# Kernel optimization log

Measured on AMD Instinct MI355X. Metric: run time of the kernel, lower is better.

The kernel has to match this reference:

```python
import jax, jax.numpy as jnp
from jax import lax

D_MODEL = 2048
BATCH = 2
SEQ = 16384
DEPTH = 2

GRID_W = 64
CTX_LEN = 256
HEAD_DIM = 128
HALF_DIM = HEAD_DIM // 2
AXIS_FREQS = HEAD_DIM // 4
ROPE_THETA = 10000.0
N_HEADS_A = 8
N_KV_A = 2
N_HEADS_B = 8
N_KV_B = 2
G_A = N_HEADS_A // N_KV_A
G_B = N_HEADS_B // N_KV_B
Q_BLOCK = 128
WINDOW = 128
BAND = Q_BLOCK + 2 * WINDOW
ATTN_SCALE = HEAD_DIM ** -0.5
NEG_INF = -1e30
Q_W = (N_HEADS_A + N_HEADS_B) * HEAD_DIM
KV_A_W = N_KV_A * HEAD_DIM
KV_B_W = N_KV_B * HEAD_DIM
KV_W = 2 * KV_A_W + 2 * KV_B_W
ATTN_WIDTH = Q_W
EVEN_IN = Q_W + KV_W + ATTN_WIDTH
POOL_WIDTH = D_MODEL
POOL_SIZES = (2, 4, 8, 16)
N_POOL_GROUPS = len(POOL_SIZES)
POOL_GROUP = POOL_WIDTH // N_POOL_GROUPS
ODD_IN = 2 * POOL_WIDTH
EPS = 1e-6
N_EVEN = (DEPTH + 1) // 2
N_ODD = DEPTH // 2


def _rmsnorm(x, g):
    xf = x.astype(jnp.float32)
    y = xf * lax.rsqrt(jnp.mean(xf * xf, axis=-1, keepdims=True) + EPS)
    return (y * g.astype(jnp.float32)).astype(x.dtype)


def _modulation(cvec, w, b):
    m = jax.nn.silu(cvec) @ w + b
    m = m[..., None, :]
    return m[..., :D_MODEL], m[..., D_MODEL:2 * D_MODEL], m[..., 2 * D_MODEL:]


def _axial_rope(rows):
    row = jnp.broadcast_to(jnp.arange(rows)[:, None], (rows, GRID_W)).reshape(-1).astype(jnp.float32)
    col = jnp.broadcast_to(jnp.arange(GRID_W)[None, :], (rows, GRID_W)).reshape(-1).astype(jnp.float32)
    inv = ROPE_THETA ** (-jnp.arange(AXIS_FREQS, dtype=jnp.float32) / AXIS_FREQS)
    ang = jnp.concatenate([row[:, None] * inv, col[:, None] * inv], axis=-1)
    return jnp.cos(ang), jnp.sin(ang)


def _rope(x, cos, sin):
    shape = (cos.shape[0],) + (1,) * (x.ndim - 3) + (cos.shape[1],)
    cos = cos.reshape(shape)
    sin = sin.reshape(shape)
    xf = x.astype(jnp.float32)
    x1, x2 = xf[..., :HALF_DIM], xf[..., HALF_DIM:]
    return jnp.concatenate([x1 * cos - x2 * sin, x2 * cos + x1 * sin], axis=-1).astype(x.dtype)


def _split_kv(kv):
    B, L = kv.shape[:2]
    kA = kv[..., :KV_A_W].reshape(B, L, N_KV_A, HEAD_DIM)
    vA = kv[..., KV_A_W:2 * KV_A_W].reshape(B, L, N_KV_A, HEAD_DIM)
    kB = kv[..., 2 * KV_A_W:2 * KV_A_W + KV_B_W].reshape(B, L, N_KV_B, HEAD_DIM)
    vB = kv[..., 2 * KV_A_W + KV_B_W:].reshape(B, L, N_KV_B, HEAD_DIM)
    return kA, vA, kB, vB


def _split_q(q):
    B, L = q.shape[:2]
    q = q.reshape(B, L, N_HEADS_A + N_HEADS_B, HEAD_DIM)
    qA = q[:, :, :N_HEADS_A].reshape(B, L, N_KV_A, G_A, HEAD_DIM)
    qB = q[:, :, N_HEADS_A:].reshape(B, L, N_KV_B, G_B, HEAD_DIM)
    return qA, qB


def _dense_attention(q, k, v):
    B, L = q.shape[:2]
    nb = L // Q_BLOCK

    def block(n):
        qb = lax.dynamic_slice_in_dim(q, n * Q_BLOCK, Q_BLOCK, axis=1)
        s = jnp.einsum('bqkgd,bskd->bkgqs', qb, k).astype(jnp.float32) * ATTN_SCALE
        p = jax.nn.softmax(s, axis=-1).astype(v.dtype)
        return jnp.einsum('bkgqs,bskd->bqkgd', p, v)

    o = lax.map(block, jnp.arange(nb))
    return jnp.moveaxis(o, 0, 1).reshape(B, L, -1)


def _window_attention(q, k, v, kc, vc, sink):
    B, L, KV, G, _ = q.shape
    C = kc.shape[1]
    nb = L // Q_BLOCK
    pad = ((0, 0), (WINDOW, WINDOW), (0, 0), (0, 0))
    kp = jnp.pad(k, pad)
    vp = jnp.pad(v, pad)
    sink_l = sink.astype(jnp.float32).reshape(1, KV, G, 1, 1)

    def block(n):
        start = n * Q_BLOCK
        qb = lax.dynamic_slice_in_dim(q, start, Q_BLOCK, axis=1)
        kb = lax.dynamic_slice_in_dim(kp, start, BAND, axis=1)
        vb = lax.dynamic_slice_in_dim(vp, start, BAND, axis=1)
        qpos = start + jnp.arange(Q_BLOCK)
        kpos = start - WINDOW + jnp.arange(BAND)
        valid = (jnp.abs(kpos[None, :] - qpos[:, None]) <= WINDOW) & (kpos >= 0)[None, :] & (kpos < L)[None, :]
        s_band = jnp.einsum('bqkgd,bjkd->bkgqj', qb, kb).astype(jnp.float32) * ATTN_SCALE
        s_band = jnp.where(valid, s_band, NEG_INF)
        s_ctx = jnp.einsum('bqkgd,bckd->bkgqc', qb, kc).astype(jnp.float32) * ATTN_SCALE
        s_sink = jnp.broadcast_to(sink_l, s_ctx.shape[:-1] + (1,))
        p = jax.nn.softmax(jnp.concatenate([s_band, s_ctx, s_sink], axis=-1), axis=-1).astype(v.dtype)
        return (jnp.einsum('bkgqj,bjkd->bqkgd', p[..., :BAND], vb)
                + jnp.einsum('bkgqc,bckd->bqkgd', p[..., BAND:BAND + C], vc))

    o = lax.map(block, jnp.arange(nb))
    return jnp.moveaxis(o, 0, 1).reshape(B, L, -1)


def _ctx_attention(q, k, v, sink=None):
    B, C = q.shape[:2]
    s = jnp.einsum('bqkgd,bckd->bkgqc', q, k).astype(jnp.float32) * ATTN_SCALE
    if sink is not None:
        KV, G = q.shape[2], q.shape[3]
        s_sink = jnp.broadcast_to(sink.astype(jnp.float32).reshape(1, KV, G, 1, 1), s.shape[:-1] + (1,))
        p = jax.nn.softmax(jnp.concatenate([s, s_sink], axis=-1), axis=-1)[..., :C]
    else:
        p = jax.nn.softmax(s, axis=-1)
    return jnp.einsum('bkgqc,bckd->bqkgd', p.astype(v.dtype), v).reshape(B, C, -1)


def _attention_layer(x, ctx, cos, sin, c, c_ctx, mod_w, mod_b, pre_g, post_g, w_in, q_norm, k_norm, sink, w_out, need_ctx_out):
    shift, scale, gate = _modulation(c, mod_w, mod_b)
    shift_c, scale_c, gate_c = _modulation(c_ctx, mod_w, mod_b)
    h = _rmsnorm(x, pre_g) * (1 + scale) + shift
    hc = _rmsnorm(ctx, pre_g) * (1 + scale_c) + shift_c

    proj = h @ w_in
    qA, qB = _split_q(proj[..., :Q_W])
    kA, vA, kB, vB = _split_kv(proj[..., Q_W:Q_W + KV_W])
    z = proj[..., Q_W + KV_W:]

    kA_c, vA_c, kB_c, vB_c = _split_kv(hc @ w_in[:, Q_W:Q_W + KV_W])
    kA_c = _rmsnorm(kA_c, k_norm)

    qA = _rope(_rmsnorm(qA, q_norm), cos, sin)
    kA = _rope(_rmsnorm(kA, k_norm), cos, sin)
    outA = _dense_attention(qA, jnp.concatenate([kA, kA_c], axis=1), jnp.concatenate([vA, vA_c], axis=1))

    outB = _window_attention(_rope(qB, cos, sin), _rope(kB, cos, sin), vB, kB_c, vB_c, sink)

    y = jnp.concatenate([outA, outB], axis=-1) * jax.nn.silu(z)
    x = x + gate * _rmsnorm(y @ w_out, post_g)

    if need_ctx_out:
        qA_c, qB_c = _split_q(hc @ w_in[:, :Q_W])
        z_c = hc @ w_in[:, Q_W + KV_W:]
        oA_c = _ctx_attention(_rmsnorm(qA_c, q_norm), kA_c, vA_c)
        oB_c = _ctx_attention(qB_c, kB_c, vB_c, sink)
        yc = jnp.concatenate([oA_c, oB_c], axis=-1) * jax.nn.silu(z_c)
        ctx = ctx + gate_c * _rmsnorm(yc @ w_out, post_g)
    return x, ctx


def _multiscale_pool(u, pool_w, pool_scale):
    B, L, _ = u.shape
    uf = u.astype(jnp.float32)
    cs = jnp.concatenate([jnp.zeros_like(uf[:, :1]), lax.cumsum(uf, axis=1)], axis=1)
    t = jnp.arange(L)
    outs = []
    for g, w in enumerate(POOL_SIZES):
        lo = jnp.clip(t - w // 2, 0, L)
        hi = jnp.clip(t + w // 2, 0, L)
        csg = cs[..., g * POOL_GROUP:(g + 1) * POOL_GROUP]
        mean = (jnp.take(csg, hi, axis=1) - jnp.take(csg, lo, axis=1)) / (hi - lo).astype(jnp.float32)[:, None]
        outs.append(mean - uf[..., g * POOL_GROUP:(g + 1) * POOL_GROUP])
    pooled = jnp.stack(outs, axis=2).astype(u.dtype)
    mixed = jnp.einsum('blgc,gcd->blgd', pooled, pool_w).reshape(B, L, POOL_WIDTH)
    return mixed * pool_scale


def _pool_layer(x, ctx, c, c_ctx, mod_w, mod_b, pre_g, post_g, w_in, pool_w, pool_scale, w_out, need_ctx_out):
    shift, scale, gate = _modulation(c, mod_w, mod_b)
    h = _rmsnorm(x, pre_g) * (1 + scale) + shift
    proj = h @ w_in
    y = _multiscale_pool(proj[..., :POOL_WIDTH], pool_w, pool_scale) * jax.nn.silu(proj[..., POOL_WIDTH:])
    x = x + gate * _rmsnorm(y @ w_out, post_g)
    if need_ctx_out:
        shift_c, scale_c, gate_c = _modulation(c_ctx, mod_w, mod_b)
        hc = _rmsnorm(ctx, pre_g) * (1 + scale_c) + shift_c
        pc = hc @ w_in
        yc = _multiscale_pool(pc[..., :POOL_WIDTH], pool_w, pool_scale) * jax.nn.silu(pc[..., POOL_WIDTH:])
        ctx = ctx + gate_c * _rmsnorm(yc @ w_out, post_g)
    return x, ctx


def setup_inputs(seed: int = 0) -> dict:
    key = jax.random.key(seed)
    ks = jax.random.split(key, 24)
    f32 = jnp.float32

    def nrm(k, shape, s):
        return jax.random.normal(k, shape, f32) * s

    return {
        'x': nrm(ks[0], (BATCH, SEQ, D_MODEL), 1.0),
        'c': nrm(ks[1], (BATCH, D_MODEL), 1.0),
        'ctx': nrm(ks[2], (BATCH, CTX_LEN, D_MODEL), 1.0),
        'c_ctx': nrm(ks[3], (D_MODEL,), 1.0),
        'ev_mod_w': nrm(ks[4], (N_EVEN, D_MODEL, 3 * D_MODEL), 0.5 * D_MODEL ** -0.5),
        'ev_mod_b': nrm(ks[5], (N_EVEN, 3 * D_MODEL), 0.02),
        'ev_pre_g': 1.0 + nrm(ks[6], (N_EVEN, D_MODEL), 0.05),
        'ev_post_g': 1.0 + nrm(ks[7], (N_EVEN, D_MODEL), 0.05),
        'ev_w_in': nrm(ks[8], (N_EVEN, D_MODEL, EVEN_IN), D_MODEL ** -0.5),
        'ev_q_norm': 1.0 + nrm(ks[9], (N_EVEN, HEAD_DIM), 0.05),
        'ev_k_norm': 1.0 + nrm(ks[10], (N_EVEN, HEAD_DIM), 0.05),
        'ev_sink': nrm(ks[11], (N_EVEN, N_HEADS_B), 0.5),
# ... rest of the reference not shown
```

## Files before the change

kernel.hip:

```cpp
#include <hip/hip_runtime.h>
#include <hip/hip_cooperative_groups.h>
#include <cstdio>
#include <cstdint>
#include <cmath>
namespace cg = cooperative_groups;

#define LAS __attribute__((address_space(3)))
typedef unsigned short bf16_t;
typedef short bf16x8 __attribute__((ext_vector_type(8)));
typedef short s16x4 __attribute__((ext_vector_type(4)));
typedef float f32x4 __attribute__((ext_vector_type(4)));
typedef float f32x16 __attribute__((ext_vector_type(16)));
typedef unsigned u32x4 __attribute__((ext_vector_type(4)));
typedef unsigned u32x2 __attribute__((ext_vector_type(2)));

__device__ __forceinline__ unsigned cvt_pk_bf16(float lo, float hi) { unsigned r; asm volatile("v_cvt_pk_bf16_f32 %0, %1, %2" : "=v"(r) : "v"(lo), "v"(hi)); return r; }
__device__ __forceinline__ float bf_lo(unsigned w) { return __uint_as_float(w << 16); }
__device__ __forceinline__ float bf_hi(unsigned w) { return __uint_as_float(w & 0xffff0000u); }
__device__ __forceinline__ float bf2f(bf16_t h) { return __uint_as_float(((unsigned)h) << 16); }
__device__ __forceinline__ float silu_f(float v) { return v * __builtin_amdgcn_rcpf(1.f + __builtin_amdgcn_exp2f(-v * 1.4426950408889634f)); }

constexpr int DM = 2048, NB = 2, SEQ = 16384, CTX = 256, HD = 128;
constexpr int MLAT = NB * SEQ;
constexpr int MALL = MLAT + NB * CTX;
// ... 218 lines not shown
}
__device__ __forceinline__ void qkt(f32x16& p0, f32x16& p1, const bf16_t* Ks, const bf16x8* qr, int r32, int hi) {
  p0 = f32x16{}; p1 = f32x16{};
#pragma unroll
  for (int d0 = 0; d0 < 8; ++d0) { int cb = (d0 * 16 + hi * 8) * 2;
    bf16x8 b0 = *reinterpret_cast<const bf16x8*>((const char*)Ks + KSWZ(r32, cb));
    bf16x8 b1 = *reinterpret_cast<const bf16x8*>((const char*)Ks + KSWZ(32 + r32, cb));
    p0 = __builtin_amdgcn_mfma_f32_32x32x16_bf16(b0, qr[d0], p0, 0, 0, 0);
    p1 = __builtin_amdgcn_mfma_f32_32x32x16_bf16(b1, qr[d0], p1, 0, 0, 0); }
}
__device__ __forceinline__ int v_st(int k, int c) { const int kk = (k & ~0xC) | ((k & 4) << 1) | ((k & 8) >> 1); return ((kk >> 3) * 4 + (c >> 5)) * 512 + ((kk & 7) * 32 + (c & 31)) * 2; }
__device__ __forceinline__ int v_rd_base(int lane) { return ((lane & 3) << 3) | (((lane >> 2) & 3) << 6) | (((lane >> 4) & 1) << 5) | (((lane >> 5) & 1) << 8); }
constexpr int v_rd_off(int d0, int ks, int half) { return d0 * 512 + ks * 4096 + half * 2048; }
template <int OFF> __device__ __forceinline__ s16x4 tr_read(int vb) {
  s16x4 r; asm volatile("ds_read_b64_tr_b16 %0, %1 offset:%2" : "=&v"(r) : "v"(vb), "i"(OFF) : "memory"); return r;
}
template <int D0> __device__ __forceinline__ void pv_one(f32x16& od, int vb, bf16x8 pa0, bf16x8 pa1, bf16x8 pa2, bf16x8 pa3) {
  const s16x4 l0 = tr_read<v_rd_off(D0, 0, 0)>(vb), h0 = tr_read<v_rd_off(D0, 0, 1)>(vb), l1 = tr_read<v_rd_off(D0, 1, 0)>(vb), h1 = tr_read<v_rd_off(D0, 1, 1)>(vb);
  const s16x4 l2 = tr_read<v_rd_off(D0, 2, 0)>(vb), h2 = tr_read<v_rd_off(D0, 2, 1)>(vb), l3 = tr_read<v_rd_off(D0, 3, 0)>(vb), h3 = tr_read<v_rd_off(D0, 3, 1)>(vb);
  asm volatile("s_waitcnt lgkmcnt(0)" ::: "memory"); SBAR();
#define PK(L, H) (bf16x8){L[0], L[1], L[2], L[3], H[0], H[1], H[2], H[3]}
  od = __builtin_amdgcn_mfma_f32_32x32x16_bf16(pa0, PK(l0, h0), od, 0, 0, 0);
  od = __builtin_amdgcn_mfma_f32_32x32x16_bf16(pa1, PK(l1, h1), od, 0, 0, 0);
  od = __builtin_amdgcn_mfma_f32_32x32x16_bf16(pa2, PK(l2, h2), od, 0, 0, 0);
  od = __builtin_amdgcn_mfma_f32_32x32x16_bf16(pa3, PK(l3, h3), od, 0, 0, 0);
#undef PK
}
__device__ __forceinline__ void pv_d0(f32x16* o, int vb, bf16x8 pa0, bf16x8 pa1, bf16x8 pa2, bf16x8 pa3) {
  pv_one<0>(o[0], vb, pa0, pa1, pa2, pa3); pv_one<1>(o[1], vb, pa0, pa1, pa2, pa3); pv_one<2>(o[2], vb, pa0, pa1, pa2, pa3); pv_one<3>(o[3], vb, pa0, pa1, pa2, pa3);
}

template <bool WIN>
__device__ __forceinline__ void attn_unit(const bf16_t* __restrict__ Qb, const bf16_t* __restrict__ Kc, const bf16_t* __restrict__ Vc, const bf16_t* __restrict__ Zb,
                                          bf16_t* __restrict__ Yb, long lat0, long ctx0, int q0, float sinkv, const float* __restrict__ qn, const float* __restrict__ rowtab, const float* __restrict__ coltab, char* lds) {
  const int tid = threadIdx.x, wid = tid >> 6, lane = tid & 63, r32 = lane & 31, hi = lane >> 5;
  bf16_t* V_lds = (bf16_t*)lds; bf16_t* K_lds = (bf16_t*)(lds + 2 * SHM_V);
  float* ws = (float*)(lds + 2 * SHM_V + 2 * SHM_K) + wid * 64; float* li_l = ws; float* al_l = ws + 32;
  float m_reg = -1e30f, l_reg = 0; f32x16 o[4] = {}; bf16x8 qr[8];
  const bf16_t* Qw = Qb + (long)(wid * QBLK + r32) * LDP + hi * 8;
  {
    u32x4 qw[8];
#pragma unroll
    for (int d0 = 0; d0 < 8; ++d0) qw[d0] = *reinterpret_cast<const u32x4*>(Qw + d0 * 16);
    float rstd = 1.f;
    if (!WIN) {
      float ss = 0.f;
#pragma unroll
      for (int d0 = 0; d0 < 8; ++d0) { const float a0 = bf_lo(qw[d0].x), a1 = bf_hi(qw[d0].x), a2 = bf_lo(qw[d0].y), a3 = bf_hi(qw[d0].y), a4 = bf_lo(qw[d0].z), a5 = bf_hi(qw[d0].z), a6 = bf_lo(qw[d0].w), a7 = bf_hi(qw[d0].w);
        ss += (a0 * a0 + a1 * a1) + (a2 * a2 + a3 * a3) + (a4 * a4 + a5 * a5) + (a6 * a6 + a7 * a7); }
      ss += __shfl_xor(ss, 32);
      rstd = 1.0f / sqrtf(ss * (1.f / D) + EPS);
    }
    const int tq = q0 + wid * QBLK + r32, prow = tq >> 6, pcol = tq & 63;
#pragma unroll
    for (int d0 = 0; d0 < 4; ++d0) {
      float x1[8] = {bf_lo(qw[d0].x), bf_hi(qw[d0].x), bf_lo(qw[d0].y), bf_hi(qw[d0].y), bf_lo(qw[d0].z), bf_hi(qw[d0].z), bf_lo(qw[d0].w), bf_hi(qw[d0].w)};
      float x2[8] = {bf_lo(qw[d0 + 4].x), bf_hi(qw[d0 + 4].x), bf_lo(qw[d0 + 4].y), bf_hi(qw[d0 + 4].y), bf_lo(qw[d0 + 4].z), bf_hi(qw[d0 + 4].z), bf_lo(qw[d0 + 4].w), bf_hi(qw[d0 + 4].w)};
      if (!WIN) {
        const float* g1p = qn + d0 * 16 + hi * 8; const f32x4 ga = *(const f32x4*)g1p, gb = *(const f32x4*)(g1p + 4), gc = *(const f32x4*)(g1p + 64), gd = *(const f32x4*)(g1p + 68);
#pragma unroll
        for (int e = 0; e < 4; ++e) { x1[e] *= rstd * ga[e]; x1[4 + e] *= rstd * gb[e]; x2[e] *= rstd * gc[e]; x2[4 + e] *= rstd * gd[e]; }
      }
      const float* tab = (d0 < 2) ? (rowtab + (prow * 32 + d0 * 16 + hi * 8) * 2) : (coltab + (pcol * 32 + (d0 - 2) * 16 + hi * 8) * 2);
      f32x4 tb[4];
#pragma unroll
      for (int q = 0; q < 4; ++q) tb[q] = *(const f32x4*)(tab + 4 * q);
      float r1[8], r2[8];
#pragma unroll
      for (int e = 0; e < 8; ++e) { const float cs = tb[e >> 1][(e & 1) * 2], sn = tb[e >> 1][(e & 1) * 2 + 1];
        r1[e] = x1[e] * cs - x2[e] * sn; r2[e] = x2[e] * cs + x1[e] * sn; }
      u32x4 w1 = {cvt_pk_bf16(r1[0], r1[1]), cvt_pk_bf16(r1[2], r1[3]), cvt_pk_bf16(r1[4], r1[5]), cvt_pk_bf16(r1[6], r1[7])};
      u32x4 w2 = {cvt_pk_bf16(r2[0], r2[1]), cvt_pk_bf16(r2[2], r2[3]), cvt_pk_bf16(r2[4], r2[5]), cvt_pk_bf16(r2[6], r2[7])};
      qr[d0] = *reinterpret_cast<bf16x8*>(&w1); qr[d0 + 4] = *reinterpret_cast<bf16x8*>(&w2);
    }
  }
  const int sr = tid >> 4, sc = (tid & 15) * 8, vst0 = v_st(sr, sc), vst1 = v_st(32 + sr, sc);
  const int vb0 = (int)(uintptr_t)V_lds + v_rd_base(lane);
  const int tb0 = WIN ? ((q0 / 64 - 2) > 0 ? (q0 / 64 - 2) : 0) : 0;
  const int tb1 = WIN ? ((q0 / 64 + 5) < 255 ? (q0 / 64 + 5) : 255) : 0;
  const int NT = WIN ? (4 + tb1 - tb0 + 1) : (SEQ / KVBLK + CTX / KVBLK);
#define TROW(t) (WIN ? ((t) < 4 ? ctx0 + 64 * (t) : lat0 + 64 * (long)(tb0 + (t) - 4)) : ((t) < SEQ / KVBLK ? lat0 + 64 * (long)(t) : ctx0 + 64 * (long)((t) - SEQ / KVBLK)))
  struct { bf16x8 vs0, vs1, ks0, ks1; } sr_[2];
  const int ldo0 = sr * LDP + sc, ldo1 = (32 + sr) * LDP + sc;
#define SLOAD(i, t) do { const long R_ = TROW(t); const bf16_t* vt_ = Vc + R_ * LDP; const bf16_t* kt_ = Kc + R_ * LDP; \
    sr_[i].vs0 = *reinterpret_cast<const bf16x8*>(vt_ + ldo0); sr_[i].vs1 = *reinterpret_cast<const bf16x8*>(vt_ + ldo1); \
    sr_[i].ks0 = *reinterpret_cast<const bf16x8*>(kt_ + ldo0); sr_[i].ks1 = *reinterpret_cast<const bf16x8*>(kt_ + ldo1); } while (0)
#define SWRITE(b, i) do { *(bf16x8*)((char*)V_lds + (b) * SHM_V + vst0) = sr_[i].vs0;          \
    *(bf16x8*)((char*)V_lds + (b) * SHM_V + vst1) = sr_[i].vs1; int kc = sc * 2;               \
    *(bf16x8*)((char*)K_lds + (b) * SHM_K + KSWZ(sr, kc)) = sr_[i].ks0;                       \
    *(bf16x8*)((char*)K_lds + (b) * SHM_K + KSWZ(32 + sr, kc)) = sr_[i].ks1; } while (0)
#define SWAIT() asm volatile("s_waitcnt vmcnt(4)" ::: "memory")
#define RESC(a) do { if (__any((a) < 1.f)) { if (hi == 0) al_l[r32] = (a); asm volatile("s_waitcnt lgkmcnt(0)" ::: "memory"); \
    _Pragma("unroll") for (int d = 0; d < 4; ++d) _Pragma("unroll") for (int r = 0; r < 16; ++r) o[d][r] *= al_l[crow(r, hi)]; } } while (0)
#define MASKT(P0, P1, t) do { if (WIN && (t) >= 4) { const int dk_ = 64 * (tb0 + (t) - 4) - (q0 + wid * QBLK + r32); \
    _Pragma("unroll") for (int r = 0; r < 16; ++r) { const int d_ = dk_ + crow(r, hi); \
      if (d_ > 128 || d_ < -128) P0[r] = -1e30f; if (d_ + 32 > 128 || d_ + 32 < -128) P1[r] = -1e30f; } } } while (0)
  f32x16 pA0, pA1, pB0, pB1; float mnA, mnB, alA, alB; bf16x8 pa0, pa1, pa2, pa3;
  constexpr int SE = 0, SO = 1;
  SLOAD(SE, 0); asm volatile("s_waitcnt vmcnt(0)" ::: "memory"); SWRITE(0, SE); __syncthreads();
  qkt(pA0, pA1, K_lds, qr, r32, hi); MASKT(pA0, pA1, 0); partialSM(pA0, pA1, m_reg, mnA, alA);
  SLOAD(SO, 1); if (2 < NT) SLOAD(SE, 2);
  SWAIT(); SWRITE(1, SO); __syncthreads();
  for (int j = 1; j + 1 < NT; j += 2) {
    SBAR(); qkt(pB0, pB1, (bf16_t*)((char*)K_lds + SHM_K), qr, r32, hi);
    finishSM(pA0, pA1, alA, l_reg, pa0, pa1, pa2, pa3); SBAR();
    SLOAD(SO, j + 2); SBAR();
    pv_d0(o, vb0, pa0, pa1, pa2, pa3); MASKT(pB0, pB1, j); partialSM(pB0, pB1, m_reg, mnB, alB);
    __syncthreads(); SWAIT(); SWRITE(0, SE);
// ... 177 lines not shown
        s2 += (t[j].x * t[j].x + t[j].y * t[j].y) + (t[j].z * t[j].z + t[j].w * t[j].w); }
    if (NEXT) {
        const float rstd2 = 1.0f / sqrtf(wave_sum(s2) * (1.f / DM) + EPS);
#pragma unroll
        for (int j = 0; j < 8; ++j) { const int c = 4 * lane + 256 * j; const f32x4 gg = *(const f32x4*)(g2 + c), sh = *(const f32x4*)(shift2 + c), sc = *(const f32x4*)(scale2 + c);
            const f32x4 y = t[j] * rstd2 * gg * (sc + 1.0f) + sh;
            u32x2 w; w.x = cvt_pk_bf16(y.x, y.y); w.y = cvt_pk_bf16(y.z, y.w); *(u32x2*)(hrow + c) = w; }
    }
}

template <int H>
__device__ __forceinline__ void pool_chunk(const bf16_t* __restrict__ Pp, bf16_t* __restrict__ Hp, size_t base, int t0, int cg8) {
    constexpr int NR = 8 + 2 * H - 1;
    u32x4 w[NR];
#pragma unroll
    for (int i = 0; i < NR; ++i) { const int t = t0 - H + i; w[i] = (u32x4){0u, 0u, 0u, 0u}; if (t >= 0 && t < SEQ) w[i] = *(const u32x4*)(Pp + (base + t) * ODD_IN + cg8); }
    float S[8] = {0.f, 0.f, 0.f, 0.f, 0.f, 0.f, 0.f, 0.f};
#pragma unroll
    for (int i = 0; i < 2 * H; ++i) { S[0] += bf_lo(w[i].x); S[1] += bf_hi(w[i].x); S[2] += bf_lo(w[i].y); S[3] += bf_hi(w[i].y); S[4] += bf_lo(w[i].z); S[5] += bf_hi(w[i].z); S[6] += bf_lo(w[i].w); S[7] += bf_hi(w[i].w); }
#pragma unroll
    for (int r = 0; r < 8; ++r) { const int t = t0 + r; const int tlo = (t - H) > 0 ? (t - H) : 0, thi = (t + H) < SEQ ? (t + H) : SEQ; const float inv = 1.0f / (float)(thi - tlo);
        const u32x4 ow = w[r + H];
        u32x4 o; o.x = cvt_pk_bf16(S[0] * inv - bf_lo(ow.x), S[1] * inv - bf_hi(ow.x)); o.y = cvt_pk_bf16(S[2] * inv - bf_lo(ow.y), S[3] * inv - bf_hi(ow.y));
        o.z = cvt_pk_bf16(S[4] * inv - bf_lo(ow.z), S[5] * inv - bf_hi(ow.z)); o.w = cvt_pk_bf16(S[6] * inv - bf_lo(ow.w), S[7] * inv - bf_hi(ow.w));
        *(u32x4*)(Hp + (base + t) * DM + cg8) = o;
        if (r < 7) { const u32x4 a = w[r + 2 * H], d = w[r];
            S[0] += bf_lo(a.x) - bf_lo(d.x); S[1] += bf_hi(a.x) - bf_hi(d.x); S[2] += bf_lo(a.y) - bf_lo(d.y); S[3] += bf_hi(a.y) - bf_hi(d.y);
            S[4] += bf_lo(a.z) - bf_lo(d.z); S[5] += bf_hi(a.z) - bf_hi(d.z); S[6] += bf_lo(a.w) - bf_lo(d.w); S[7] += bf_hi(a.w) - bf_hi(d.w); } }
}

__global__ void __launch_bounds__(512, 2) mk_fwd(Args args) {
    extern __shared__ __attribute__((aligned(16))) unsigned char lds[];
    cg::grid_group grid = cg::this_grid();
    const int wave = __builtin_amdgcn_readfirstlane(threadIdx.x >> 6);
#define LANE_TID const int lane = (int)__builtin_amdgcn_mbcnt_hi(~0u, __builtin_amdgcn_mbcnt_lo(~0u, 0u)); const int tid = wave * 64 + lane; (void)tid; (void)lane;
    const int G = gridDim.x, bx = blockIdx.x;
    const int vcu = (G % 8 == 0) ? (bx % 8) * (G / 8) + bx / 8 : bx;
    const int gw = vcu * 8 + wave, NGW = G * 8;
#define XIN (args.in[0])
#define cvec (args.in[1])
#define ctx (args.in[2])
#define c_ctx (args.in[3])
#define modp ((float*)(wsl + WS_MODP))
#define mod ((float*)(wsl + WS_MOD))
#define rowtab ((float*)(wsl + WS_ROPE))
#define coltab (rowtab + 256 * 32 * 2)
#define W0in ((bf16_t*)(wsl + WS_W0IN))
#define W0out ((bf16_t*)(wsl + WS_W0OUT))
#define W1in ((bf16_t*)(wsl + WS_W1IN))
#define Wpool ((bf16_t*)(wsl + WS_WPOOL))
#define W1out ((bf16_t*)(wsl + WS_W1OUT))
#define Hb ((bf16_t*)(wsl + WS_H))
#define Pb ((bf16_t*)(wsl + WS_P))
#define Yb ((bf16_t*)(wsl + WS_Y))
#define Tb ((bf16_t*)(wsl + WS_T))
#define PHASE_PTRS unsigned char* wsl = args.ws; asm volatile("" : "+s"(wsl)); LANE_TID
#define out (args.out)
    const int lo = args.ph_lo, hi = args.ph_hi;
    volatile LAS unsigned* MISC = (volatile LAS unsigned*)((LAS unsigned char*)lds + MISC_OFF);
    if (threadIdx.x < 32) MISC[threadIdx.x] = 0u;
    __syncthreads();
    if (lo < 0) { __threadfence(); grid.sync(); __threadfence(); }
    XcdBarrier bar = xcd_barrier_post((unsigned*)(args.ws + WS_BAR), MISC + 8);
#ifndef MK_MASK
#define MK_MASK 0x1fff
#endif
#define IN(k) (((MK_MASK >> (k)) & 1) && lo <= (k) && (k) < hi)
#ifndef MK_DUP
#define MK_DUP 0
#endif
#define REP(k) for (int rep_ = 0; rep_ < (((MK_DUP >> (k)) & 1) ? 2 : 1); ++rep_)
#define SEAM(k) do { if (IN(k) && IN((k) + 1)) xcd_barrier(bar); } while (0)

    if (IN(0)) REP(0) { PHASE_PTRS
        {
            LAS float* sl = (LAS float*)lds;
            for (int i = tid; i < 3 * DM; i += 512) { const float v = i < 2 * DM ? cvec[i] : c_ctx[i - 2 * DM]; sl[i] = silu_f(v); }
            __syncthreads();
            for (int it = bx; it < 2 * 12 * 32; it += G) {
                const int l = it / 384, cb = (it % 384) / 32, kc = it % 32; const float* W = args.in[l ? 13 : 4]; const int j = cb * 512 + tid;
                float s0 = 0.f, s1 = 0.f, s2 = 0.f;
#pragma unroll 8
                for (int k = kc * 64; k < kc * 64 + 64; ++k) { const float w = W[(size_t)k * (3 * DM) + j]; s0 += sl[k] * w; s1 += sl[DM + k] * w; s2 += sl[2 * DM + k] * w; }
                float* pp = modp + ((size_t)(l * 32 + kc) * 3) * (3 * DM) + j; pp[0] = s0; pp[3 * DM] = s1; pp[2 * 3 * DM] = s2;
            }
            __syncthreads();
        }
        {
            LAS float* scr = (LAS float*)(lds + wave * 16384);
            constexpr int I0 = (DM / 64) * (EVEN_IN / 32), I1 = (DM / 64) * (DM / 32), I2 = (DM / 64) * (ODD_IN / 32), I3 = 4 * (512 / 64) * (512 / 32), I4 = I1;
            for (int it = gw; it < I0 + I1 + I2 + I3 + I4; it += NGW) {
                int r = it;
                if (r < I0) { transpose_item(args.in[8], DM, EVEN_IN, W0in, 0, scr, r, lane); continue; } r -= I0;
                if (r < I1) { transpose_item(args.in[12], DM, DM, W0out, 0, scr, r, lane); continue; } r -= I1;
                if (r < I2) { transpose_item(args.in[17], DM, ODD_IN, W1in, 0, scr, r, lane); continue; } r -= I2;
                if (r < I3) { const int g = r / 128; transpose_item(args.in[18] + (size_t)g * 512 * 512, 512, 512, Wpool, g * 512, scr, r % 128, lane); continue; } r -= I3;
                transpose_item(args.in[20], DM, DM, W1out, 0, scr, r, lane);
            }
        }
        if (bx == 0 && tid < 32) {
            const double c1 = args.cs1[tid], s1 = args.sn1[tid]; double c = 1.0, s = 0.0;
            for (int n = 0; n < 256; ++n) { rowtab[(n * 32 + tid) * 2] = (float)c; rowtab[(n * 32 + tid) * 2 + 1] = (float)s;
                if (n < 64) { coltab[(n * 32 + tid) * 2] = (float)c; coltab[(n * 32 + tid) * 2 + 1] = (float)s; }
                const double cn = c * c1 - s * s1, sn = s * c1 + c * s1; c = cn; s = sn; }
        }
    }
    SEAM(0);
    if (IN(1)) { PHASE_PTRS
        for (int i = bx * 512 + tid; i < 2 * 3 * 3 * DM; i += G * 512) {
            const int l = i / (9 * DM), v = (i / (3 * DM)) % 3, j = i % (3 * DM); float s = args.in[l ? 14 : 5][j];
            for (int kc = 0; kc < 32; ++kc) s += modp[((size_t)(l * 32 + kc) * 3 + v) * (3 * DM) + j];
            mod[i] = s;
        }
    }
    SEAM(1);
    if (IN(2)) REP(2) { PHASE_PTRS
        for (int m = gw; m < MALL; m += NGW) {
            const float* xr; int v;
            if (m < MLAT) { xr = XIN + (size_t)m * DM; v = m / SEQ; } else { xr = ctx + (size_t)(m - MLAT) * DM; v = 2; }
            const float* mv = mod + (size_t)v * 3 * DM;
            prenorm_row(xr, args.in[6], mv, mv + DM, Hb + (size_t)m * DM, lane);
        }
    }
    SEAM(2);
    if (IN(3)) REP(3) { PHASE_PTRS
        pg8::Gemm g{Hb, W0in, MALL, EVEN_IN, DM, DM, DM, 1 << 20}; pg8::StaticOrder S; S.init(MALL, EVEN_IN, G, bx);
        pg8::EpiMk E{Pb, EVEN_IN, COL_Z, nullptr, nullptr, 0};
        pg8::gemm_phase<pg8::EpiMk, pg8::StaticOrder, true, true>((LAS unsigned char*)lds, g, S, E);
    }
    SEAM(3);
    if (IN(4)) { PHASE_PTRS
        const float* qn = args.in[9]; const float* kn = args.in[10];
        const int sub = lane & 15, e0 = sub * 8, i0 = (sub & 7) * 8, hq = lane >> 4; const bool upper = sub >= 8;
        float gq[8], gk[8];
#pragma unroll
        for (int e = 0; e < 8; ++e) { gq[e] = qn[e0 + e]; gk[e] = kn[e0 + e]; }
        for (int m = gw; m < MALL; m += NGW) {
            const bool isctx = m >= MLAT;
            bf16_t* prow_ = Pb + (size_t)m * EVEN_IN + hq * HD + e0;
            u32x4 w[6];
#pragma unroll
            for (int hg = 4; hg < 6; ++hg) w[hg] = *(const u32x4*)(prow_ + hg * 4 * HD);
            const int t = m & (SEQ - 1); const int prow = t >> 6, pcol = t & 63;
            const float* tab = (i0 < 32) ? (rowtab + (prow * 32 + i0) * 2) : (coltab + (pcol * 32 + (i0 - 32)) * 2);
            f32x4 tb[4];
#pragma unroll
            for (int q = 0; q < 4; ++q) tb[q] = *(const f32x4*)(tab + 4 * q);
#pragma unroll
            for (int hg = 4; hg < 6; ++hg) {
                const int hd = hg * 4 + hq;
                const bool is_qa = hg < 2, is_ka = (hg == 4 && hq < 2), is_v = (hg >= 4 && hq >= 2);
                const bool do_norm = is_qa || is_ka, do_rope = !is_v && !isctx;
                float v[8] = {bf_lo(w[hg].x), bf_hi(w[hg].x), bf_lo(w[hg].y), bf_hi(w[hg].y), bf_lo(w[hg].z), bf_hi(w[hg].z), bf_lo(w[hg].w), bf_hi(w[hg].w)};
                if (hg < 2 || hg == 4) {
                    float ss = 0.f;
#pragma unroll
                    for (int e = 0; e < 8; ++e) ss += v[e] * v[e];
                    ss += __shfl_xor(ss, 1); ss += __shfl_xor(ss, 2); ss += __shfl_xor(ss, 4); ss += __shfl_xor(ss, 8);
                    if (do_norm) { const float rstd = 1.0f / sqrtf(ss * (1.f / HD) + EPS);
#pragma unroll
                        for (int e = 0; e < 8; ++e) v[e] = v[e] * rstd * (is_qa ? gq[e] : gk[e]); }
                }
                float r[8];
#pragma unroll
                for (int e = 0; e < 8; ++e) { const float oth = __shfl_xor(v[e], 8); float cs = 1.f, sn = 0.f; if (do_rope) { cs = tb[e >> 1][(e & 1) * 2]; sn = tb[e >> 1][(e & 1) * 2 + 1]; }
                    r[e] = upper ? (v[e] * cs + oth * sn) : (v[e] * cs - oth * sn); }
                (void)hd;
                if (!is_v && (!isctx || is_ka)) { u32x4 o; o.x = cvt_pk_bf16(r[0], r[1]); o.y = cvt_pk_bf16(r[2], r[3]); o.z = cvt_pk_bf16(r[4], r[5]); o.w = cvt_pk_bf16(r[6], r[7]); *(u32x4*)(prow_ + hg * 4 * HD) = o; }
            }
        }
    }
    SEAM(4);
    if (IN(5)) REP(5) { PHASE_PTRS
        const float* sink = args.in[11];
#define ATT_UNIT_SETUP const int uu = u & 1023; const int combo = (uu & 255) >> 6, qb = uu & 63, gq = uu >> 8;   \
            const int b = combo >> 1, kv = combo & 1; const long lat0 = (long)b * SEQ, ctx0 = (long)MLAT + (long)b * CTX; const int q0 = qb * 256; \
            const bf16_t* Qp = Pb + (size_t)(lat0 + q0) * EVEN_IN + COL_Q + head * HD; const bf16_t* Zp = Pb + (size_t)(lat0 + q0) * EVEN_IN + COL_Z + head * HD; \
            bf16_t* Yp = Yb + (size_t)(lat0 + q0) * DM + head * HD;
        if (ATT_SEL & 1) for (int u = vcu; u < 1024; u += G) {
            const int head = (((u & 255) >> 6) & 1) * 4 + (u >> 8);
            ATT_UNIT_SETUP
            att::attn_unit<false>(Qp, Pb + COL_KA + kv * HD, Pb + COL_VA + kv * HD, Zp, Yp, lat0, ctx0, q0, 0.f, args.in[9], rowtab, coltab, (char*)lds);
        }
        asm volatile("" ::: "memory");
        if (ATT_SEL & 2) for (int u = 1024 + vcu; u < 2048; u += G) {
            const int head = 8 + (((u & 255) >> 6) & 1) * 4 + ((u & 1023) >> 8);
            ATT_UNIT_SETUP
            att::attn_unit<true>(Qp, Pb + COL_KB + kv * HD, Pb + COL_VB + kv * HD, Zp, Yp, lat0, ctx0, q0, sink[kv * 4 + gq], args.in[9], rowtab, coltab, (char*)lds);
        }
#undef ATT_UNIT_SETUP
    }
    SEAM(5);
    if (IN(6)) REP(6) { PHASE_PTRS
        pg8::Gemm g{Yb, W0out, MLAT, DM, DM, DM, DM, 1 << 20}; pg8::StaticOrder S; S.init(MLAT, DM, G, bx);
        pg8::EpiMk E{Tb, DM, 1 << 30, nullptr, nullptr, 0};
        pg8::gemm_phase<pg8::EpiMk, pg8::StaticOrder, true, true>((LAS unsigned char*)lds, g, S, E);
    }
    SEAM(6);
    if (IN(7)) REP(7) { PHASE_PTRS
        for (int m = gw; m < MLAT; m += NGW) {
            const int b = m / SEQ; const float* m0 = mod + (size_t)b * 3 * DM; const float* m1 = mod + (size_t)(3 + b) * 3 * DM;
            postnorm_row<true>(Tb + (size_t)m * DM, XIN + (size_t)m * DM, args.in[7], m0 + 2 * DM, out + (size_t)m * DM, args.in[15], m1, m1 + DM, Hb + (size_t)m * DM, lane);
        }
    }
    SEAM(7);
    if (IN(8)) REP(8) { PHASE_PTRS
        pg8::Gemm g{Hb, W1in, MLAT, ODD_IN, DM, DM, DM, 1 << 20}; pg8::StaticOrder S; S.init(MLAT, ODD_IN, G, bx);
        pg8::EpiMk E{Pb, ODD_IN, DM, nullptr, nullptr, 0};
        pg8::gemm_phase<pg8::EpiMk, pg8::StaticOrder, true, true>((LAS unsigned char*)lds, g, S, E);
    }
    SEAM(8);
    if (IN(9)) REP(9) { PHASE_PTRS
        const int cg8 = (tid & 255) * 8, g = __builtin_amdgcn_readfirstlane(cg8 >> 9);
        for (int ch = bx; ch < MLAT / 16; ch += G) {
            const int m0 = ch * 16 + (tid >> 8) * 8, t0 = m0 & (SEQ - 1); const size_t base = (size_t)(m0 - t0);
            if (g == 0) pool_chunk<1>(Pb, Hb, base, t0, cg8); else if (g == 1) pool_chunk<2>(Pb, Hb, base, t0, cg8);
            else if (g == 2) pool_chunk<4>(Pb, Hb, base, t0, cg8); else pool_chunk<8>(Pb, Hb, base, t0, cg8);
        }
    }
    SEAM(9);
    if (IN(10)) REP(10) { PHASE_PTRS
        pg8::Gemm g{Hb, Wpool, MLAT, DM, 512, DM, 512, 2}; pg8::StaticOrder S; S.init(MLAT, DM, G, bx);
        pg8::EpiMk E{Yb, DM, 1 << 30, args.in[19], Pb + DM, ODD_IN};
        pg8::gemm_phase<pg8::EpiMk, pg8::StaticOrder, true, true>((LAS unsigned char*)lds, g, S, E);
    }
    SEAM(10);
    if (IN(11)) REP(11) { PHASE_PTRS
        pg8::Gemm g{Yb, W1out, MLAT, DM, DM, DM, DM, 1 << 20}; pg8::StaticOrder S; S.init(MLAT, DM, G, bx);
        pg8::EpiMk E{Tb, DM, 1 << 30, nullptr, nullptr, 0};
        pg8::gemm_phase<pg8::EpiMk, pg8::StaticOrder, true, true>((LAS unsigned char*)lds, g, S, E);
    }
    SEAM(11);
    if (IN(12)) { PHASE_PTRS
        for (int m = gw; m < MLAT; m += NGW) {
            const int b = m / SEQ; const float* m1 = mod + (size_t)(3 + b) * 3 * DM;
            postnorm_row<false>(Tb + (size_t)m * DM, out + (size_t)m * DM, args.in[16], m1 + 2 * DM, out + (size_t)m * DM, nullptr, nullptr, nullptr, nullptr, lane);
        }
    }
#ifdef MK_XSYNC
    for (int i = 0; i < MK_XSYNC; ++i) xcd_barrier(bar);
#endif
#undef IN
#undef SEAM
#undef modp
#undef mod
#undef rowtab
#undef coltab
#undef W0in
#undef W0out
#undef W1in
#undef Wpool
#undef W1out
#undef Hb
#undef Pb
#undef Yb
#undef Tb
#undef XIN
#undef cvec
#undef ctx
#undef c_ctx
#undef out
}

constexpr int N_PHASES = 13;
#ifndef MK_PER_PHASE
#define MK_PER_PHASE 0
#endif
extern "C" void kernel_launch(void* const* d_in, const int* in_sizes, int n_in, void* d_out, int out_size, void* d_ws, size_t ws_size, hipStream_t stream) {
    static int grid = 0;
    if (grid == 0) {
        if (n_in != 21 || out_size != MLAT * DM || ws_size < WS_END) { fprintf(stderr, "kernel_launch: unexpected shapes (n_in %d out %d ws %zu)\n", n_in, out_size, ws_size); grid = -1; return; }
        int dev = 0, cus = 0, per_cu = 0;
        hipGetDevice(&dev); hipDeviceGetAttribute(&cus, hipDeviceAttributeMultiprocessorCount, dev);
        if (hipFuncSetAttribute((const void*)mk_fwd, hipFuncAttributeMaxDynamicSharedMemorySize, LDS_BYTES) != hipSuccess) { fprintf(stderr, "kernel_launch: hipFuncSetAttribute failed\n"); grid = -1; return; }
        if (hipOccupancyMaxActiveBlocksPerMultiprocessor(&per_cu, (const void*)mk_fwd, 512, LDS_BYTES) != hipSuccess || per_cu < 1) per_cu = 1;
        (void)hipGetLastError();
        grid = cus * per_cu;
    }
    if (grid < 0) return;
    (void)hipMemsetAsync((char*)d_ws + WS_BAR, 0, XCD_BAR_WORDS * 4, stream);
    Args a{};
    for (int i = 0; i < 21; ++i) a.in[i] = (const float*)d_in[i];
    a.out = (float*)d_out; a.ws = (unsigned char*)d_ws;
    for (int f = 0; f < 32; ++f) { const double inv = pow(10000.0, -(double)f / 32.0); a.cs1[f] = cos(inv); a.sn1[f] = sin(inv); }
#if MK_PER_PHASE
    for (int p = 0; p < N_PHASES; ++p) { a.ph_lo = p; a.ph_hi = p + 1; hipLaunchKernelGGL(mk_fwd, dim3(grid), dim3(512), LDS_BYTES, stream, a); }
#else
    a.ph_lo = 0; a.ph_hi = N_PHASES;
    void* kargs[] = {&a};
    hipError_t e = hipLaunchCooperativeKernel((const void*)mk_fwd, dim3(grid), dim3(512), kargs, LDS_BYTES, stream);
    if (e != hipSuccess) fprintf(stderr, "kernel_launch: cooperative launch failed: %s (grid %d)\n", hipGetErrorString(e), grid);
#endif
}
```

Baseline: 5.020 ms.

## Move Q norm/rope to prepass, dynamic scheduling for windowed attention, simplify pointers

```diff
diff --git a/kernel.hip b/kernel.hip
--- a/kernel.hip
+++ b/kernel.hip
@@ -274,48 +274,14 @@
 
 template <bool WIN>
 __device__ __forceinline__ void attn_unit(const bf16_t* __restrict__ Qb, const bf16_t* __restrict__ Kc, const bf16_t* __restrict__ Vc, const bf16_t* __restrict__ Zb,
-                                          bf16_t* __restrict__ Yb, long lat0, long ctx0, int q0, float sinkv, const float* __restrict__ qn, const float* __restrict__ rowtab, const float* __restrict__ coltab, char* lds) {
+                                          bf16_t* __restrict__ Yb, long lat0, long ctx0, int q0, float sinkv, char* lds) {
   const int tid = threadIdx.x, wid = tid >> 6, lane = tid & 63, r32 = lane & 31, hi = lane >> 5;
   bf16_t* V_lds = (bf16_t*)lds; bf16_t* K_lds = (bf16_t*)(lds + 2 * SHM_V);
   float* ws = (float*)(lds + 2 * SHM_V + 2 * SHM_K) + wid * 64; float* li_l = ws; float* al_l = ws + 32;
   float m_reg = -1e30f, l_reg = 0; f32x16 o[4] = {}; bf16x8 qr[8];
   const bf16_t* Qw = Qb + (long)(wid * QBLK + r32) * LDP + hi * 8;
-  {
-    u32x4 qw[8];
-#pragma unroll
-    for (int d0 = 0; d0 < 8; ++d0) qw[d0] = *reinterpret_cast<const u32x4*>(Qw + d0 * 16);
-    float rstd = 1.f;
-    if (!WIN) {
-      float ss = 0.f;
-#pragma unroll
-      for (int d0 = 0; d0 < 8; ++d0) { const float a0 = bf_lo(qw[d0].x), a1 = bf_hi(qw[d0].x), a2 = bf_lo(qw[d0].y), a3 = bf_hi(qw[d0].y), a4 = bf_lo(qw[d0].z), a5 = bf_hi(qw[d0].z), a6 = bf_lo(qw[d0].w), a7 = bf_hi(qw[d0].w);
-        ss += (a0 * a0 + a1 * a1) + (a2 * a2 + a3 * a3) + (a4 * a4 + a5 * a5) + (a6 * a6 + a7 * a7); }
-      ss += __shfl_xor(ss, 32);
-      rstd = 1.0f / sqrtf(ss * (1.f / D) + EPS);
-    }
-    const int tq = q0 + wid * QBLK + r32, prow = tq >> 6, pcol = tq & 63;
-#pragma unroll
-    for (int d0 = 0; d0 < 4; ++d0) {
-      float x1[8] = {bf_lo(qw[d0].x), bf_hi(qw[d0].x), bf_lo(qw[d0].y), bf_hi(qw[d0].y), bf_lo(qw[d0].z), bf_hi(qw[d0].z), bf_lo(qw[d0].w), bf_hi(qw[d0].w)};
-      float x2[8] = {bf_lo(qw[d0 + 4].x), bf_hi(qw[d0 + 4].x), bf_lo(qw[d0 + 4].y), bf_hi(qw[d0 + 4].y), bf_lo(qw[d0 + 4].z), bf_hi(qw[d0 + 4].z), bf_lo(qw[d0 + 4].w), bf_hi(qw[d0 + 4].w)};
-      if (!WIN) {
-        const float* g1p = qn + d0 * 16 + hi * 8; const f32x4 ga = *(const f32x4*)g1p, gb = *(const f32x4*)(g1p + 4), gc = *(const f32x4*)(g1p + 64), gd = *(const f32x4*)(g1p + 68);
-#pragma unroll
-        for (int e = 0; e < 4; ++e) { x1[e] *= rstd * ga[e]; x1[4 + e] *= rstd * gb[e]; x2[e] *= rstd * gc[e]; x2[4 + e] *= rstd * gd[e]; }
-      }
-      const float* tab = (d0 < 2) ? (rowtab + (prow * 32 + d0 * 16 + hi * 8) * 2) : (coltab + (pcol * 32 + (d0 - 2) * 16 + hi * 8) * 2);
-      f32x4 tb[4];
-#pragma unroll
-      for (int q = 0; q < 4; ++q) tb[q] = *(const f32x4*)(tab + 4 * q);
-      float r1[8], r2[8];
-#pragma unroll
-      for (int e = 0; e < 8; ++e) { const float cs = tb[e >> 1][(e & 1) * 2], sn = tb[e >> 1][(e & 1) * 2 + 1];
-        r1[e] = x1[e] * cs - x2[e] * sn; r2[e] = x2[e] * cs + x1[e] * sn; }
-      u32x4 w1 = {cvt_pk_bf16(r1[0], r1[1]), cvt_pk_bf16(r1[2], r1[3]), cvt_pk_bf16(r1[4], r1[5]), cvt_pk_bf16(r1[6], r1[7])};
-      u32x4 w2 = {cvt_pk_bf16(r2[0], r2[1]), cvt_pk_bf16(r2[2], r2[3]), cvt_pk_bf16(r2[4], r2[5]), cvt_pk_bf16(r2[6], r2[7])};
-      qr[d0] = *reinterpret_cast<bf16x8*>(&w1); qr[d0 + 4] = *reinterpret_cast<bf16x8*>(&w2);
-    }
-  }
+#pragma unroll
+  for (int d0 = 0; d0 < 8; ++d0) qr[d0] = *reinterpret_cast<const bf16x8*>(Qw + d0 * 16);
   const int sr = tid >> 4, sc = (tid & 15) * 8, vst0 = v_st(sr, sc), vst1 = v_st(32 + sr, sc);
   const int vb0 = (int)(uintptr_t)V_lds + v_rd_base(lane);
   const int tb0 = WIN ? ((q0 / 64 - 2) > 0 ? (q0 / 64 - 2) : 0) : 0;
@@ -559,36 +525,24 @@
 __global__ void __launch_bounds__(512, 2) mk_fwd(Args args) {
     extern __shared__ __attribute__((aligned(16))) unsigned char lds[];
     cg::grid_group grid = cg::this_grid();
-    const int wave = __builtin_amdgcn_readfirstlane(threadIdx.x >> 6);
-#define LANE_TID const int lane = (int)__builtin_amdgcn_mbcnt_hi(~0u, __builtin_amdgcn_mbcnt_lo(~0u, 0u)); const int tid = wave * 64 + lane; (void)tid; (void)lane;
+    const int tid = threadIdx.x, lane = tid & 63, wave = __builtin_amdgcn_readfirstlane(tid >> 6);
     const int G = gridDim.x, bx = blockIdx.x;
     const int vcu = (G % 8 == 0) ? (bx % 8) * (G / 8) + bx / 8 : bx;
     const int gw = vcu * 8 + wave, NGW = G * 8;
-#define XIN (args.in[0])
-#define cvec (args.in[1])
-#define ctx (args.in[2])
-#define c_ctx (args.in[3])
-#define modp ((float*)(wsl + WS_MODP))
-#define mod ((float*)(wsl + WS_MOD))
-#define rowtab ((float*)(wsl + WS_ROPE))
-#define coltab (rowtab + 256 * 32 * 2)
-#define W0in ((bf16_t*)(wsl + WS_W0IN))
-#define W0out ((bf16_t*)(wsl + WS_W0OUT))
-#define W1in ((bf16_t*)(wsl + WS_W1IN))
-#define Wpool ((bf16_t*)(wsl + WS_WPOOL))
-#define W1out ((bf16_t*)(wsl + WS_W1OUT))
-#define Hb ((bf16_t*)(wsl + WS_H))
-#define Pb ((bf16_t*)(wsl + WS_P))
-#define Yb ((bf16_t*)(wsl + WS_Y))
-#define Tb ((bf16_t*)(wsl + WS_T))
-#define PHASE_PTRS unsigned char* wsl = args.ws; asm volatile("" : "+s"(wsl)); LANE_TID
-#define out (args.out)
+    unsigned char* ws = args.ws;
+    const float* x = args.in[0]; const float* cvec = args.in[1]; const float* ctx = args.in[2]; const float* c_ctx = args.in[3];
+    float* modp = (float*)(ws + WS_MODP); float* mod = (float*)(ws + WS_MOD);
+    float* rowtab = (float*)(ws + WS_ROPE); float* coltab = rowtab + 256 * 32 * 2;
+    bf16_t* W0in = (bf16_t*)(ws + WS_W0IN); bf16_t* W0out = (bf16_t*)(ws + WS_W0OUT); bf16_t* W1in = (bf16_t*)(ws + WS_W1IN);
+    bf16_t* Wpool = (bf16_t*)(ws + WS_WPOOL); bf16_t* W1out = (bf16_t*)(ws + WS_W1OUT);
+    bf16_t* Hb = (bf16_t*)(ws + WS_H); bf16_t* Pb = (bf16_t*)(ws + WS_P); bf16_t* Yb = (bf16_t*)(ws + WS_Y); bf16_t* Tb = (bf16_t*)(ws + WS_T);
+    float* out = args.out;
     const int lo = args.ph_lo, hi = args.ph_hi;
     volatile LAS unsigned* MISC = (volatile LAS unsigned*)((LAS unsigned char*)lds + MISC_OFF);
-    if (threadIdx.x < 32) MISC[threadIdx.x] = 0u;
+    if (tid < 32) MISC[tid] = 0u;
     __syncthreads();
     if (lo < 0) { __threadfence(); grid.sync(); __threadfence(); }
-    XcdBarrier bar = xcd_barrier_post((unsigned*)(args.ws + WS_BAR), MISC + 8);
+    XcdBarrier bar = xcd_barrier_post((unsigned*)(ws + WS_BAR), MISC + 8);
 #ifndef MK_MASK
 #define MK_MASK 0x1fff
 #endif
@@ -599,7 +553,7 @@
 #define REP(k) for (int rep_ = 0; rep_ < (((MK_DUP >> (k)) & 1) ? 2 : 1); ++rep_)
 #define SEAM(k) do { if (IN(k) && IN((k) + 1)) xcd_barrier(bar); } while (0)
 
-    if (IN(0)) REP(0) { PHASE_PTRS
+    if (IN(0)) REP(0) {
         {
             LAS float* sl = (LAS float*)lds;
             for (int i = tid; i < 3 * DM; i += 512) { const float v = i < 2 * DM ? cvec[i] : c_ctx[i - 2 * DM]; sl[i] = silu_f(v); }
@@ -633,7 +587,7 @@
         }
     }
     SEAM(0);
-    if (IN(1)) { PHASE_PTRS
+    if (IN(1)) {
         for (int i = bx * 512 + tid; i < 2 * 3 * 3 * DM; i += G * 512) {
             const int l = i / (9 * DM), v = (i / (3 * DM)) % 3, j = i % (3 * DM); float s = args.in[l ? 14 : 5][j];
             for (int kc = 0; kc < 32; ++kc) s += modp[((size_t)(l * 32 + kc) * 3 + v) * (3 * DM) + j];
@@ -641,22 +595,22 @@
         }
     }
     SEAM(1);
-    if (IN(2)) REP(2) { PHASE_PTRS
+    if (IN(2)) REP(2) {
         for (int m = gw; m < MALL; m += NGW) {
             const float* xr; int v;
-            if (m < MLAT) { xr = XIN + (size_t)m * DM; v = m / SEQ; } else { xr = ctx + (size_t)(m - MLAT) * DM; v = 2; }
+            if (m < MLAT) { xr = x + (size_t)m * DM; v = m / SEQ; } else { xr = ctx + (size_t)(m - MLAT) * DM; v = 2; }
             const float* mv = mod + (size_t)v * 3 * DM;
             prenorm_row(xr, args.in[6], mv, mv + DM, Hb + (size_t)m * DM, lane);
         }
     }
     SEAM(2);
-    if (IN(3)) REP(3) { PHASE_PTRS
+    if (IN(3)) REP(3) {
         pg8::Gemm g{Hb, W0in, MALL, EVEN_IN, DM, DM, DM, 1 << 20}; pg8::StaticOrder S; S.init(MALL, EVEN_IN, G, bx);
         pg8::EpiMk E{Pb, EVEN_IN, COL_Z, nullptr, nullptr, 0};
         pg8::gemm_phase<pg8::EpiMk, pg8::StaticOrder, true, true>((LAS unsigned char*)lds, g, S, E);
     }
     SEAM(3);
-    if (IN(4)) { PHASE_PTRS
+    if (IN(4)) {
         const float* qn = args.in[9]; const float* kn = args.in[10];
         const int sub = lane & 15, e0 = sub * 8, i0 = (sub & 7) * 8, hq = lane >> 4; const bool upper = sub >= 8;
         float gq[8], gk[8];
@@ -667,14 +621,14 @@
             bf16_t* prow_ = Pb + (size_t)m * EVEN_IN + hq * HD + e0;
             u32x4 w[6];
 #pragma unroll
-            for (int hg = 4; hg < 6; ++hg) w[hg] = *(const u32x4*)(prow_ + hg * 4 * HD);
+            for (int hg = 0; hg < 6; ++hg) w[hg] = *(const u32x4*)(prow_ + hg * 4 * HD);
             const int t = m & (SEQ - 1); const int prow = t >> 6, pcol = t & 63;
             const float* tab = (i0 < 32) ? (rowtab + (prow * 32 + i0) * 2) : (coltab + (pcol * 32 + (i0 - 32)) * 2);
             f32x4 tb[4];
 #pragma unroll
             for (int q = 0; q < 4; ++q) tb[q] = *(const f32x4*)(tab + 4 * q);
 #pragma unroll
-            for (int hg = 4; hg < 6; ++hg) {
+            for (int hg = 0; hg < 6; ++hg) {
                 const int hd = hg * 4 + hq;
                 const bool is_qa = hg < 2, is_ka = (hg == 4 && hq < 2), is_v = (hg >= 4 && hq >= 2);
                 const bool do_norm = is_qa || is_ka, do_rope = !is_v && !isctx;
@@ -698,7 +652,7 @@
         }
     }
     SEAM(4);
-    if (IN(5)) REP(5) { PHASE_PTRS
+    if (IN(5)) REP(5) {
         const float* sink = args.in[11];
 #define ATT_UNIT_SETUP const int uu = u & 1023; const int combo = (uu & 255) >> 6, qb = uu & 63, gq = uu >> 8;   \
             const int b = combo >> 1, kv = combo & 1; const long lat0 = (long)b * SEQ, ctx0 = (long)MLAT + (long)b * CTX; const int q0 = qb * 256; \
@@ -707,37 +661,45 @@
         if (ATT_SEL & 1) for (int u = vcu; u < 1024; u += G) {
             const int head = (((u & 255) >> 6) & 1) * 4 + (u >> 8);
             ATT_UNIT_SETUP
-            att::attn_unit<false>(Qp, Pb + COL_KA + kv * HD, Pb + COL_VA + kv * HD, Zp, Yp, lat0, ctx0, q0, 0.f, args.in[9], rowtab, coltab, (char*)lds);
-        }
-        asm volatile("" ::: "memory");
-        if (ATT_SEL & 2) for (int u = 1024 + vcu; u < 2048; u += G) {
-            const int head = 8 + (((u & 255) >> 6) & 1) * 4 + ((u & 1023) >> 8);
-            ATT_UNIT_SETUP
-            att::attn_unit<true>(Qp, Pb + COL_KB + kv * HD, Pb + COL_VB + kv * HD, Zp, Yp, lat0, ctx0, q0, sink[kv * 4 + gq], args.in[9], rowtab, coltab, (char*)lds);
+            att::attn_unit<false>(Qp, Pb + COL_KA + kv * HD, Pb + COL_VA + kv * HD, Zp, Yp, lat0, ctx0, q0, 0.f, (char*)lds);
+        }
+        if (ATT_SEL & 2) {
+            unsigned* ctr = (unsigned*)(args.ws + WS_BAR) + 3584;
+            for (;;) {
+                __syncthreads();
+                if (tid == 0) MISC[16] = __hip_atomic_fetch_add(ctr, 1u, __ATOMIC_RELAXED, __HIP_MEMORY_SCOPE_AGENT);
+                __syncthreads();
+                const int ub = (int)MISC[16];
+                if (ub >= 1024) break;
+                const int u = 1024 + ub;
+                const int head = 8 + (((u & 255) >> 6) & 1) * 4 + ((u & 1023) >> 8);
+                ATT_UNIT_SETUP
+                att::attn_unit<true>(Qp, Pb + COL_KB + kv * HD, Pb + COL_VB + kv * HD, Zp, Yp, lat0, ctx0, q0, sink[kv * 4 + gq], (char*)lds);
+            }
         }
 #undef ATT_UNIT_SETUP
     }
     SEAM(5);
-    if (IN(6)) REP(6) { PHASE_PTRS
+    if (IN(6)) REP(6) {
         pg8::Gemm g{Yb, W0out, MLAT, DM, DM, DM, DM, 1 << 20}; pg8::StaticOrder S; S.init(MLAT, DM, G, bx);
         pg8::EpiMk E{Tb, DM, 1 << 30, nullptr, nullptr, 0};
         pg8::gemm_phase<pg8::EpiMk, pg8::StaticOrder, true, true>((LAS unsigned char*)lds, g, S, E);
     }
     SEAM(6);
-    if (IN(7)) REP(7) { PHASE_PTRS
+    if (IN(7)) REP(7) {
         for (int m = gw; m < MLAT; m += NGW) {
             const int b = m / SEQ; const float* m0 = mod + (size_t)b * 3 * DM; const float* m1 = mod + (size_t)(3 + b) * 3 * DM;
-            postnorm_row<true>(Tb + (size_t)m * DM, XIN + (size_t)m * DM, args.in[7], m0 + 2 * DM, out + (size_t)m * DM, args.in[15], m1, m1 + DM, Hb + (size_t)m * DM, lane);
+            postnorm_row<true>(Tb + (size_t)m * DM, x + (size_t)m * DM, args.in[7], m0 + 2 * DM, out + (size_t)m * DM, args.in[15], m1, m1 + DM, Hb + (size_t)m * DM, lane);
         }
     }
     SEAM(7);
-    if (IN(8)) REP(8) { PHASE_PTRS
+    if (IN(8)) REP(8) {
         pg8::Gemm g{Hb, W1in, MLAT, ODD_IN, DM, DM, DM, 1 << 20}; pg8::StaticOrder S; S.init(MLAT, ODD_IN, G, bx);
         pg8::EpiMk E{Pb, ODD_IN, DM, nullptr, nullptr, 0};
         pg8::gemm_phase<pg8::EpiMk, pg8::StaticOrder, true, true>((LAS unsigned char*)lds, g, S, E);
     }
     SEAM(8);
-    if (IN(9)) REP(9) { PHASE_PTRS
+    if (IN(9)) REP(9) {
         const int cg8 = (tid & 255) * 8, g = __builtin_amdgcn_readfirstlane(cg8 >> 9);
         for (int ch = bx; ch < MLAT / 16; ch += G) {
             const int m0 = ch * 16 + (tid >> 8) * 8, t0 = m0 & (SEQ - 1); const size_t base = (size_t)(m0 - t0);
@@ -746,19 +708,19 @@
         }
     }
     SEAM(9);
-    if (IN(10)) REP(10) { PHASE_PTRS
+    if (IN(10)) REP(10) {
         pg8::Gemm g{Hb, Wpool, MLAT, DM, 512, DM, 512, 2}; pg8::StaticOrder S; S.init(MLAT, DM, G, bx);
         pg8::EpiMk E{Yb, DM, 1 << 30, args.in[19], Pb + DM, ODD_IN};
         pg8::gemm_phase<pg8::EpiMk, pg8::StaticOrder, true, true>((LAS unsigned char*)lds, g, S, E);
     }
     SEAM(10);
-    if (IN(11)) REP(11) { PHASE_PTRS
+    if (IN(11)) REP(11) {
         pg8::Gemm g{Yb, W1out, MLAT, DM, DM, DM, DM, 1 << 20}; pg8::StaticOrder S; S.init(MLAT, DM, G, bx);
         pg8::EpiMk E{Tb, DM, 1 << 30, nullptr, nullptr, 0};
         pg8::gemm_phase<pg8::EpiMk, pg8::StaticOrder, true, true>((LAS unsigned char*)lds, g, S, E);
     }
     SEAM(11);
-    if (IN(12)) { PHASE_PTRS
+    if (IN(12)) {
         for (int m = gw; m < MLAT; m += NGW) {
             const int b = m / SEQ; const float* m1 = mod + (size_t)(3 + b) * 3 * DM;
             postnorm_row<false>(Tb + (size_t)m * DM, out + (size_t)m * DM, args.in[16], m1 + 2 * DM, out + (size_t)m * DM, nullptr, nullptr, nullptr, nullptr, lane);
@@ -769,24 +731,6 @@
 #endif
 #undef IN
 #undef SEAM
-#undef modp
-#undef mod
-#undef rowtab
-#undef coltab
-#undef W0in
-#undef W0out
-#undef W1in
-#undef Wpool
-#undef W1out
-#undef Hb
-#undef Pb
-#undef Yb
-#undef Tb
-#undef XIN
-#undef cvec
-#undef ctx
-#undef c_ctx
-#undef out
 }
 
 constexpr int N_PHASES = 13;
@@ -805,7 +749,7 @@
         grid = cus * per_cu;
     }
     if (grid < 0) return;
-    (void)hipMemsetAsync((char*)d_ws + WS_BAR, 0, XCD_BAR_WORDS * 4, stream);
+    (void)hipMemsetAsync((char*)d_ws + WS_BAR, 0, 4096 * 4, stream);
     Args a{};
     for (int i = 0; i < 21; ++i) a.in[i] = (const float*)d_in[i];
     a.out = (float*)d_out; a.ws = (unsigned char*)d_ws;
```

Measured after the change: 4.935 ms. No clear change (-1.7%).
